# Performance work log

Hardware: AMD Instinct MI355X
Metric: run time of the kernel (lower is better)

The kernel has to match this reference:

```python
import math
import jax, jax.numpy as jnp
from jax import lax
import numpy as np

D_MODEL = 1024
BATCH = 4
SEQ = 8192
DEPTH = 2
DEC_BATCH = 16
DEC_SEQ = 4096

HEAD_DIM = 64
GW = D_MODEL // 4
N_HEADS = GW // HEAD_DIM
MLA_Q_RANK = D_MODEL // 4
MLA_KV_RANK = D_MODEL // 8
MLA_NOPE_DIM = HEAD_DIM
MLA_ROPE_DIM = HEAD_DIM // 2
MLA_V_DIM = HEAD_DIM
ROPE_BASE = 10000.0
ATTN_BLOCK = 128
GRID_W = 64
NA_KH_MAX = 8
NA_KW = 16
NA_QROWS = 2
NA_QCOL = 16
NA_KCOL = 32
HG_CHUNK = 32
RW_W_RANK = 64
RW_A_RANK = 64
RW_G_RANK = 128
RW_DECAY_SCALE = math.exp(-0.5)
RW_GN_EPS = 64e-5
N_EXPERTS = 16
D_EXPERT = 512
CAPACITY = 2
D_PLE = 256
ALPHA = (2 * DEPTH) ** 0.25
BETA = (8 * DEPTH) ** -0.25
A_COLS = MLA_Q_RANK + MLA_KV_RANK + MLA_ROPE_DIM
B_COLS = 3 * GW
C_COLS = 5 * GW
D_COLS = 3 * GW + 2 * RW_W_RANK + 2 * RW_A_RANK + RW_G_RANK
D_IN = A_COLS + B_COLS + C_COLS + D_COLS
F32 = jnp.float32


def _split(z, widths):
    return jnp.split(z, np.cumsum(widths)[:-1].tolist(), axis=-1)


def _rmsnorm(x, g, eps=1e-6):
    xf = x.astype(F32)
    y = xf * lax.rsqrt(jnp.mean(xf * xf, axis=-1, keepdims=True) + eps)
    return (y * g.astype(F32)).astype(x.dtype)


def _layernorm(x, g, b, eps=1e-5):
    xf = x.astype(F32)
    mu = jnp.mean(xf, axis=-1, keepdims=True)
    var = jnp.mean(jnp.square(xf - mu), axis=-1, keepdims=True)
    return ((xf - mu) * lax.rsqrt(var + eps) * g.astype(F32) + b.astype(F32)).astype(x.dtype)


def _rope(x, cos, sin):
    xf = x.astype(F32)
    x1, x2 = jnp.split(xf, 2, axis=-1)
    return jnp.concatenate([x1 * cos - x2 * sin, x1 * sin + x2 * cos], axis=-1).astype(x.dtype)


def _bidir(fwd, bwd):
    return jnp.stack([fwd, jnp.flip(bwd, axis=1)])


def _merge_dirs(o):
    return o[0] + jnp.flip(o[1], axis=1)


def _heads(t):
    return t.reshape(t.shape[:-1] + (N_HEADS, HEAD_DIM))


def _mla(zA, gq, gkv, wuq, wuk, wuv):
    B, N, _ = zA.shape
    cq, ckv, kr = _split(zA, (MLA_Q_RANK, MLA_KV_RANK, MLA_ROPE_DIM))
    q = (_rmsnorm(cq, gq) @ wuq).reshape(B, N, N_HEADS, MLA_NOPE_DIM + MLA_ROPE_DIM)
    q_nope, q_rope = q[..., :MLA_NOPE_DIM], q[..., MLA_NOPE_DIM:]
    ckv = _rmsnorm(ckv, gkv)
    k_nope = (ckv @ wuk).reshape(B, N, N_HEADS, MLA_NOPE_DIM)
    v = (ckv @ wuv).reshape(B, N, N_HEADS, MLA_V_DIM)
    inv_freq = ROPE_BASE ** (-jnp.arange(0, MLA_ROPE_DIM, 2, dtype=F32) / MLA_ROPE_DIM)
    ang = jnp.arange(N, dtype=F32)[:, None] * inv_freq[None, :]
    cos, sin = jnp.cos(ang), jnp.sin(ang)
    q_rope = _rope(q_rope, cos[:, None, :], sin[:, None, :])
    k_rope = _rope(kr, cos, sin)
    scale = (MLA_NOPE_DIM + MLA_ROPE_DIM) ** -0.5
    nb = N // ATTN_BLOCK
    qn = q_nope.reshape(B, nb, ATTN_BLOCK, N_HEADS, MLA_NOPE_DIM).transpose(1, 0, 2, 3, 4)
    qr = q_rope.reshape(B, nb, ATTN_BLOCK, N_HEADS, MLA_ROPE_DIM).transpose(1, 0, 2, 3, 4)

    def block(args):
        qn_b, qr_b = args
        s = (jnp.einsum('bqhd,bkhd->bhqk', qn_b, k_nope)
             + jnp.einsum('bqhr,bkr->bhqk', qr_b, k_rope)).astype(F32) * scale
        pr = jax.nn.softmax(s, axis=-1).astype(v.dtype)
        return jnp.einsum('bhqk,bkhd->bqhd', pr, v)

    o = lax.map(block, (qn, qr))
    return o.transpose(1, 0, 2, 3, 4).reshape(B, N, N_HEADS * MLA_V_DIM)


def _neighbourhood_attention(zB, bias):
    B, N, _ = zB.shape
    rows = N // GRID_W
    kh = min(NA_KH_MAX, rows)
    kbh = min(kh + NA_QROWS - 1, rows)
    n_rb = rows // NA_QROWS
    n_cb = GRID_W // NA_QCOL
    q, k, v = _split(zB, (GW, GW, GW))
    grid = lambda t: t.reshape(B, rows, GRID_W, N_HEADS, HEAD_DIM)
    q = grid(q * (HEAD_DIM ** -0.5)).reshape(B, rows, n_cb, NA_QCOL, N_HEADS, HEAD_DIM)
    qcol = np.arange(n_cb)[:, None] * NA_QCOL + np.arange(NA_QCOL)[None, :]
    kstart = np.clip(np.arange(n_cb) * NA_QCOL - NA_KW // 2, 0, GRID_W - NA_KCOL)
    kcol = kstart[:, None] + np.arange(NA_KCOL)[None, :]
    k = grid(k)[:, :, kcol]
    v = grid(v)[:, :, kcol]
    cstart = np.clip(qcol - NA_KW // 2, 0, GRID_W - NA_KW)
    col_ok = (kcol[:, None, :] >= cstart[..., None]) & (kcol[:, None, :] < cstart[..., None] + NA_KW)
    dcol = np.clip(kcol[:, None, :] - qcol[..., None] + NA_KW - 1, 0, 2 * NA_KW - 2)

    def row_block(rb):
        qrow = rb * NA_QROWS + jnp.arange(NA_QROWS)
        rstart = jnp.clip(qrow - kh // 2, 0, rows - kh)
        k0 = jnp.clip(rstart[0], 0, rows - kbh)
        krow = k0 + jnp.arange(kbh)
        row_ok = (krow[None, :] >= rstart[:, None]) & (krow[None, :] < rstart[:, None] + kh)
        drow = jnp.clip(krow[None, :] - qrow[:, None] + NA_KH_MAX - 1, 0, 2 * NA_KH_MAX - 2)
        q_b = lax.dynamic_slice_in_dim(q, rb * NA_QROWS, NA_QROWS, axis=1)
        k_b = lax.dynamic_slice_in_dim(k, k0, kbh, axis=1)
        v_b = lax.dynamic_slice_in_dim(v, k0, kbh, axis=1)
        s = jnp.einsum('bicuhd,bjcwhd->bhciujw', q_b, k_b).astype(F32)
        s = s + bias[:, drow[None, :, None, :, None], dcol[:, None, :, None, :]].astype(F32)
        mask = row_ok[None, :, None, :, None] & col_ok[:, None, :, None, :]
        s = jnp.where(mask, s, -jnp.inf)
        pr = jax.nn.softmax(s.reshape(s.shape[:-2] + (kbh * NA_KCOL,)), axis=-1)
        pr = pr.reshape(s.shape).astype(v.dtype)
        return jnp.einsum('bhciujw,bjcwhd->bicuhd', pr, v_b)

    o = lax.map(row_block, jnp.arange(n_rb))
    return o.transpose(1, 0, 2, 3, 4, 5, 6).reshape(B, N, GW)


def _hgrn2(zC, lb, gnorm):
    B, N, _ = zC.shape
    L = HG_CHUNK
    nc = N // L
    zf = zC.astype(F32)
    q, f_fw, f_bw, i_in, g = _split(zf, (GW,) * 5)
    lb = lb.astype(F32)
    f_fw = lb[0] + (1.0 - lb[0]) * jax.nn.sigmoid(f_fw)
    f_bw = lb[1] + (1.0 - lb[1]) * jax.nn.sigmoid(f_bw)

    def chunked(t):
        return _heads(t).reshape(2, B, nc, L, N_HEADS, HEAD_DIM).transpose(2, 0, 1, 4, 3, 5)

    qs = chunked(_bidir(q, q))
    ks = chunked(_bidir(1.0 - f_fw, 1.0 - f_bw))
    vs = chunked(_bidir(i_in, i_in))
    gs = chunked(_bidir(jnp.log(f_fw), jnp.log(f_bw)))
    tri = np.tril(np.ones((L, L), dtype=bool))[:, :, None]

    def step(S, inp):
        qc, kc, vc, gc = inp
        b = jnp.cumsum(gc, axis=-2)
        o_inter = jnp.einsum('zbhtd,zbhdv->zbhtv', qc * jnp.exp(b), S)
        diff = b[..., :, None, :] - b[..., None, :, :]
        dec = jnp.exp(jnp.where(tri, diff, -jnp.inf))
        att = jnp.einsum('zbhtd,zbhsd,zbhtsd->zbhts', qc, kc, dec)
        o = o_inter + jnp.einsum('zbhts,zbhsv->zbhtv', att, vc)
        bl = b[..., -1:, :]
        S = (jnp.exp(bl)[..., 0, :, None] * S
             + jnp.einsum('zbhsd,zbhsv->zbhdv', kc * jnp.exp(bl - b), vc))
        return S, o

    S0 = jnp.zeros((2, B, N_HEADS, HEAD_DIM, HEAD_DIM), F32)
    _, o = lax.scan(step, S0, (qs, ks, vs, gs))
    o = o.transpose(1, 2, 0, 4, 3, 5).reshape(2, B, N, N_HEADS, HEAD_DIM)
    o = _rmsnorm(_merge_dirs(o), gnorm.reshape(N_HEADS, HEAD_DIM)).reshape(B, N, GW)
    return (o * jax.nn.silu(g)).astype(zC.dtype)


def _rwkv7(zD, mu, w0, w_up, a0, a_up, g_up, k_k, k_a, r_k, ln_w, ln_b):
    B, N, _ = zD.shape
    zf = zD.astype(F32)
    mu = mu.astype(F32)
    zp = jnp.pad(zf, ((0, 0), (1, 1), (0, 0)))
    zf = zf + mu[0] * (zp[:, :-2] - zf) + mu[1] * (zp[:, 2:] - zf)
    r, k, v, wdf, wdb, adf, adb, gd = _split(
        zf, (GW, GW, GW, RW_W_RANK, RW_W_RANK, RW_A_RANK, RW_A_RANK, RW_G_RANK))
    w0, w_up, a0, a_up = w0.astype(F32), w_up.astype(F32), a0.astype(F32), a_up.astype(F32)
    dec_f = jnp.exp(-RW_DECAY_SCALE * jax.nn.sigmoid(w0[0] + jnp.tanh(wdf) @ w_up[0]))
    dec_b = jnp.exp(-RW_DECAY_SCALE * jax.nn.sigmoid(w0[1] + jnp.tanh(wdb) @ w_up[1]))
    a_f = jax.nn.sigmoid(a0[0] + adf @ a_up[0])
    a_b = jax.nn.sigmoid(a0[1] + adb @ a_up[1])
    g = jax.nn.sigmoid(gd) @ g_up.astype(F32)
    r, k, v = _heads(r), _heads(k), _heads(v)
    dec_f, dec_b, a_f, a_b = _heads(dec_f), _heads(dec_b), _heads(a_f), _heads(a_b)
    kk = k * k_k.astype(F32).reshape(N_HEADS, HEAD_DIM)
    kk = kk / jnp.maximum(jnp.sqrt(jnp.sum(kk * kk, axis=-1, keepdims=True)), 1e-12)
    ka = k_a.astype(F32).reshape(N_HEADS, HEAD_DIM)
    kt_f = k * (1.0 + (a_f - 1.0) * ka)
    kt_b = k * (1.0 + (a_b - 1.0) * ka)
    tm = lambda t: t.transpose(2, 0, 1, 3, 4)
    xs = (tm(_bidir(r, r)), tm(_bidir(dec_f, dec_b)), tm(_bidir(kk, kk)),
          tm(_bidir(a_f, a_b)), tm(_bidir(kt_f, kt_b)), tm(_bidir(v, v)))

    def step(S, inp):
        r_t, w_t, kk_t, a_t, k_t, v_t = inp
        sa = jnp.einsum('zbhvk,zbhk->zbhv', S, -kk_t)
        S = (S * w_t[..., None, :] + sa[..., :, None] * (kk_t * a_t)[..., None, :]
             + v_t[..., :, None] * k_t[..., None, :])
        return S, jnp.einsum('zbhvk,zbhk->zbhv', S, r_t)

    S0 = jnp.zeros((2, B, N_HEADS, HEAD_DIM, HEAD_DIM), F32)
    _, o = lax.scan(step, S0, xs)
    o = _merge_dirs(o.transpose(1, 2, 0, 3, 4))
    o = _layernorm(o, ln_w.reshape(N_HEADS, HEAD_DIM), ln_b.reshape(N_HEADS, HEAD_DIM), RW_GN_EPS)
    bonus = jnp.sum(r * k * r_k.astype(F32).reshape(N_HEADS, HEAD_DIM), axis=-1, keepdims=True) * v
    return ((o + bonus).reshape(B, N, GW) * g).astype(zD.dtype)


def _expert_choice_ffn(x, w_router, w1, w3, w2):
    B, N, D = x.shape
    T = B * N
    xt = x.reshape(T, D)
    aff = jax.nn.softmax((xt @ w_router).astype(F32), axis=-1)
    cap = CAPACITY * T // N_EXPERTS
    gate, idx = lax.top_k(aff.T, cap)

    def body(y, e_in):
# ... rest of the reference not shown
```

## Files before the change

### kernel.hip

```cpp
#include <hip/hip_runtime.h>
#include <hip/hip_cooperative_groups.h>
#include <cstdio>
#include <cmath>
#include <cstring>
namespace cg = cooperative_groups;

typedef unsigned short u16;
using bf16x8 = __attribute__((ext_vector_type(8))) short;
using f32x4 = __attribute__((ext_vector_type(4))) float;
using f32x16 = __attribute__((ext_vector_type(16))) float;

#define REP_INPROJ 0
#define REP_ATTN 0
#define REP_NA 0
#define REP_SCAN 0
#define REP_MOE1 0
#define REP_MOE2 0
#define REP_SYNC 0
#define REP_MIX 0
#define REP_GEMMS 0
#define DI __device__ __forceinline__
#define NTHR 256
#define T_ALL 98304
#define T_SUB 32768
// ... 196 lines not shown
#pragma unroll
    for (int i = 0; i < 4; i++)
      __builtin_amdgcn_global_load_lds((const unsigned*)(bp[i] + k0), (unsigned*)(B + wid * 1024 + i * 4096), 16, 0, 0);
    if constexpr (AF32) {
#pragma unroll
      for (int i = 0; i < 8; i++) raf[i] = *(const float4*)(apf[i] + k0);
    } else {
#pragma unroll
      for (int i = 0; i < 4; i++)
        __builtin_amdgcn_global_load_lds((const unsigned*)(aph[i] + k0), (unsigned*)(A + wid * 1024 + i * 4096), 16, 0, 0);
    }
  };
  auto astore = [&](int buf) {
    if constexpr (AF32) {
      char* A = lds + buf * G_STAGE;
#pragma unroll
      for (int i = 0; i < 8; i++) asm volatile("" : "+v"(raf[i].x), "+v"(raf[i].y), "+v"(raf[i].z), "+v"(raf[i].w));
#pragma unroll
      for (int i = 0; i < 8; i++)
        *(uint2*)(A + afoff + i * 2048) = make_uint2(pack2(raf[i].x, raf[i].y), pack2(raf[i].z, raf[i].w));
    }
  };
  const int abase = (wr * 64 + fr) * 128, bbase = 16384 + (wc * 64 + fr) * 128;
  const int sw0 = ((fq) ^ (fr >> 1)) * 16, sw1 = ((4 + fq) ^ (fr >> 1)) * 16;

  const int nk = K >> 6;
  issue(0, 0);
  astore(0);
  __syncthreads();
  for (int kt = 0; kt < nk; kt++) {
    if (kt + 1 < nk) issue((kt + 1) & 1, (kt + 1) << 6);
    __builtin_amdgcn_sched_barrier(0);
    const char* S = lds + (kt & 1) * G_STAGE;
#pragma unroll
    for (int kk = 0; kk < 2; kk++) {
      const int sw = kk ? sw1 : sw0;
      bf16x8 af[4], bfr[4];
#pragma unroll
      for (int m = 0; m < 4; m++) af[m] = *(const bf16x8*)(S + abase + m * 2048 + sw);
#pragma unroll
      for (int n = 0; n < 4; n++) bfr[n] = *(const bf16x8*)(S + bbase + n * 2048 + sw);
#pragma unroll
      for (int m = 0; m < 4; m++)
#pragma unroll
        for (int n = 0; n < 4; n++) acc[m][n] = __builtin_amdgcn_mfma_f32_16x16x32_bf16(bfr[n], af[m], acc[m][n], 0, 0, 0);
    }
    __builtin_amdgcn_sched_barrier(0);
    if (kt + 1 < nk) astore((kt + 1) & 1);
    __syncthreads();
  }
  epi(acc, wr * 64 + fr, wc * 64 + fq * 4);
}

#define EPI_LOOP(...)                                    \
  _Pragma("unroll") for (int m = 0; m < 4; m++)          \
  _Pragma("unroll") for (int n = 0; n < 4; n++) {        \
    const int row = rbase + m * 16;                      \
    const int col = cbase + n * 16;                      \
    const f32x4 v = acc[m][n];                           \
    __VA_ARGS__                                          \
  }

DI void st_bf4(u16* dst, f32x4 v) { *(uint2*)dst = make_uint2(pack2(v[0], v[1]), pack2(v[2], v[3])); }

DI const float* xin_row(const Params& p, int l, int tg) {
  if (l == 0) return tg < 32768 ? p.x_prompt + (size_t)tg * 1024 : p.x_sample + (size_t)(tg - 32768) * 1024;
  return p.out + (size_t)tg * 1024;
}

DI void phase_inproj(const Params& p, int l, int tok0, char* lds, int bid, int nb, int tid) {
  const int NT = 29, MT = T_SUB / 128;
  for (int it = 0;; it++) {
    int nt, mt;
    if (!xcd_tile(it, bid, nb, MT, NT, mt, nt)) break;
    int m0 = mt * 128, n0 = nt * 128;
    auto rowfn = [&](int r) -> const void* { return p.xb + (size_t)(tok0 + m0 + r) * 1024; };
    u16* z = p.z;
    auto epi = [&](f32x4(&acc)[4][4], int rbase, int cbase) {
      EPI_LOOP({
        int c = n0 + col;
        if (c < ZLD) st_bf4(z + (size_t)(m0 + row) * ZLD + c, v);
      })
    };
    gemm_tile<false>(rowfn, p.w_in_t + ((size_t)l * 3712 + n0) * 1024, 1024, epi, lds, tid);
  }
}

DI void phase_prep(const Params& p, int l, int N, int bid, int nb, int tid) {
  const int lane = tid & 63, wv = tid >> 6;
  const float* gq = p.mla_gq + l * 256;
  const float* gkv = p.mla_gkv + l * 128;
  const float* lb = p.lb + l * 512;
  const float* mu0 = p.rw_mu + (size_t)l * 2 * 1152;
  const float* mu1 = mu0 + 1152;
  const float* k_k = p.rw_kk + l * 256;
  const float* r_k = p.rw_rk + l * 256;
  for (int t = bid * 4 + wv; t < T_SUB; t += nb * 4) {
    u16* zr = p.z + (size_t)t * ZLD;
    const int n = t & (N - 1);
    {
      uint2 raw = *(const uint2*)(zr + lane * 4);
      float v0 = blo(raw.x), v1 = bhi(raw.x), v2 = blo(raw.y), v3 = bhi(raw.y);
      float ss = wave_sum(v0 * v0 + v1 * v1 + v2 * v2 + v3 * v3);
      float ri = rsqrtf(ss * (1.f / 256.f) + 1e-6f);
      const float* g = gq + lane * 4;
      *(uint2*)(p.cqn + (size_t)t * 256 + lane * 4) =
          make_uint2(pack2(v0 * ri * g[0], v1 * ri * g[1]), pack2(v2 * ri * g[2], v3 * ri * g[3]));
    }
    {
      unsigned raw = *(const unsigned*)(zr + 256 + lane * 2);
      float v0 = blo(raw), v1 = bhi(raw);
      float ss = wave_sum(v0 * v0 + v1 * v1);
      float ri = rsqrtf(ss * (1.f / 128.f) + 1e-6f);
      *(unsigned*)(p.ckvn + (size_t)t * 128 + lane * 2) = pack2(v0 * ri * gkv[lane * 2], v1 * ri * gkv[lane * 2 + 1]);
    }
    if (lane < 16) {
      float x1 = bf2f(zr[384 + lane]), x2 = bf2f(zr[400 + lane]);
      float c = p.ropec[n * 16 + lane], s = p.ropes[n * 16 + lane];
      u16 k1 = f2bf(x1 * c - x2 * s), k2 = f2bf(x1 * s + x2 * c);
      u16* kb = p.Kb + (size_t)t * 384;
#pragma unroll
      for (int h = 0; h < 4; h++) {
        kb[h * 96 + 64 + lane] = k1;
        kb[h * 96 + 80 + lane] = k2;
      }
    }
    {
      uint4* ptr = (uint4*)(zr + ZC_OFF + 256 + lane * 8);
      uint4 raw = *ptr;
      const float* lbp = lb + lane * 8;
      unsigned w[4] = {raw.x, raw.y, raw.z, raw.w};
#pragma unroll
      for (int j = 0; j < 4; j++) {
        float a = blo(w[j]), b = bhi(w[j]);
        float la = lbp[2 * j], lb2 = lbp[2 * j + 1];
        a = la + (1.f - la) * sigm(a);
        b = lb2 + (1.f - lb2) * sigm(b);
        w[j] = pack2(a, b);
      }
      *ptr = make_uint4(w[0], w[1], w[2], w[3]);
    }
    {
      const u16* zd = zr + ZD_OFF;
      const bool hp = n > 0, hn = n < N - 1;
      float rr[4], kx[4], vx[4];
#pragma unroll
      for (int part = 0; part < 3; part++) {
        int c = part * 256 + lane * 4;
        uint2 cur = *(const uint2*)(zd + c);
        uint2 prv = hp ? *(const uint2*)(zd - ZLD + c) : make_uint2(0, 0);
        uint2 nxt = hn ? *(const uint2*)(zd + ZLD + c) : make_uint2(0, 0);
        float cz[4] = {blo(cur.x), bhi(cur.x), blo(cur.y), bhi(cur.y)};
        float pz[4] = {blo(prv.x), bhi(prv.x), blo(prv.y), bhi(prv.y)};
        float nz[4] = {blo(nxt.x), bhi(nxt.x), blo(nxt.y), bhi(nxt.y)};
#pragma unroll
        for (int j = 0; j < 4; j++) {
          float o = cz[j] + mu0[c + j] * (pz[j] - cz[j]) + mu1[c + j] * (nz[j] - cz[j]);
          if (part == 0) rr[j] = o;
          if (part == 1) kx[j] = o;
          if (part == 2) vx[j] = o;
        }
      }
      int c4 = lane * 4;
      *(uint2*)(p.rs + (size_t)t * 256 + c4) = make_uint2(pack2(rr[0], rr[1]), pack2(rr[2], rr[3]));
      *(uint2*)(p.ks + (size_t)t * 256 + c4) = make_uint2(pack2(kx[0], kx[1]), pack2(kx[2], kx[3]));
      *(uint2*)(p.vs + (size_t)t * 256 + c4) = make_uint2(pack2(vx[0], vx[1]), pack2(vx[2], vx[3]));
      float kq[4], ss = 0.f, bo = 0.f;
#pragma unroll
      for (int j = 0; j < 4; j++) {
        kq[j] = kx[j] * k_k[c4 + j];
        ss += kq[j] * kq[j];
        bo += rr[j] * kx[j] * r_k[c4 + j];
      }
      ss = reduce16(ss);
      bo = reduce16(bo);
      float inv = 1.f / fmaxf(sqrtf(ss), 1e-12f);
      *(uint2*)(p.kk + (size_t)t * 256 + c4) = make_uint2(pack2(kq[0] * inv, kq[1] * inv), pack2(kq[2] * inv, kq[3] * inv));
      if ((lane & 15) == 0) p.bonus[(size_t)t * 4 + (lane >> 4)] = bo;
#pragma unroll
      for (int i = 0; i < 6; i++) {
        int c = 768 + lane + 64 * i;
        float cz = bf2f(zd[c]);
        float pz = hp ? bf2f(zd[c - ZLD]) : 0.f;
        float nz = hn ? bf2f(zd[c + ZLD]) : 0.f;
        float o = cz + mu0[c] * (pz - cz) + mu1[c] * (nz - cz);
        if (i < 2) o = tanh_(o);
        else if (i >= 4) o = sigm(o);
        p.S1[(size_t)t * 384 + lane + 64 * i] = f2bf(o);
      }
    }
  }
}

DI void phase_smallgemm(const Params& p, int l, int B, int N, char* lds, int bid, int nb, int tid) {
  TileIter it{bid, nb, 0};
  const int MT = T_SUB / 128;
  {
    const int NT = 3;
    for (int itx = 0;; itx++) {
      int nt, mt;
      if (!xcd_tile(itx, bid, nb, MT, NT, mt, nt)) break;
      int m0 = mt * 128, n0 = nt * 128;
      auto rowfn = [&](int r) -> const void* { return p.cqn + (size_t)(m0 + r) * 256; };
      u16* Q = p.Q;
      auto epi = [&](f32x4(&acc)[4][4], int rbase, int cbase) {
        const float SC = 0.10206207261596577f * LOG2E;
        EPI_LOOP({ st_bf4(Q + (size_t)(m0 + row) * 384 + n0 + col, v * SC); })
      };
      gemm_tile<false>(rowfn, p.wuq_t + ((size_t)l * 384 + n0) * 256, 256, epi, lds, tid);
    }
  }
  {
    const int NT = 4;
    for (int itx = 0;; itx++) {
      int nt, mt;
      if (!xcd_tile(itx, bid, nb, MT, NT, mt, nt)) break;
      int m0 = mt * 128, n0 = nt * 128;
      auto rowfn = [&](int r) -> const void* { return p.ckvn + (size_t)(m0 + r) * 128; };
// ... 121 lines not shown
      u32x4_t o1 = {pack2(ra[0], ra[1]), pack2(ra[2], ra[3]), pack2(ra[4], ra[5]), pack2(ra[6], ra[7])};
      u32x4_t o2 = {pack2(rb[0], rb[1]), pack2(rb[2], rb[3]), pack2(rb[4], rb[5]), pack2(rb[6], rb[7])};
      qf[4] = __builtin_bit_cast(bf16x8, o1);
      qf[5] = __builtin_bit_cast(bf16x8, o2);
    }
    const u16* Kg = p.Kb + tb * 384 + h * 96;
    const u16* Vg = p.Vt + ((size_t)(b * 4 + h) * 64) * N;
    uint4 kr0, kr1, kr2, vr0, vr1;
    const int lkey = tid >> 2, lpart = tid & 3;
    const int lrow = swap23(lkey);
#define AT_GLOAD(kt_)                                                              \
  {                                                                                \
    const u16* kp_ = Kg + (size_t)((kt_) * 64 + lkey) * 384 + lpart * 24;          \
    kr0 = *(const uint4*)(kp_);                                                    \
    kr1 = *(const uint4*)(kp_ + 8);                                                \
    kr2 = *(const uint4*)(kp_ + 16);                                               \
    const u16* vp_ = Vg + (size_t)lkey * N + (kt_) * 64 + lpart * 16;              \
    vr0 = *(const uint4*)(vp_);                                                    \
    vr1 = *(const uint4*)(vp_ + 8);                                                \
  }
#define AT_LSTORE(buf_)                                                            \
  {                                                                                \
    char* Kl_ = lds + (buf_) * AT_BUF;                                             \
    char* Vl_ = Kl_ + 64 * AT_KP;                                                  \
    *(uint4*)(Kl_ + lrow * AT_KP + (lpart * 3 + 0) * 16) = kr0;                    \
    *(uint4*)(Kl_ + lrow * AT_KP + (lpart * 3 + 1) * 16) = kr1;                    \
    *(uint4*)(Kl_ + lrow * AT_KP + (lpart * 3 + 2) * 16) = kr2;                    \
    *(uint4*)(Vl_ + lkey * AT_VP + (lpart * 2 + 0) * 16) = vr0;                    \
    *(uint4*)(Vl_ + lkey * AT_VP + (lpart * 2 + 1) * 16) = vr1;                    \
  }
    f32x16 O0, O1;
#pragma unroll
    for (int i = 0; i < 16; i++) { O0[i] = 0.f; O1[i] = 0.f; }
    float mrun = -1e30f, lrun = 0.f;
    const int nt = N >> 6;
    __syncthreads();
    AT_GLOAD(0);
    AT_LSTORE(0);
    __syncthreads();
    for (int kt = 0; kt < nt; kt++) {
      if (kt + 1 < nt) AT_GLOAD(kt + 1);
      __builtin_amdgcn_sched_barrier(0);
      const char* Kl = lds + (kt & 1) * AT_BUF;
      const char* Vl = Kl + 64 * AT_KP;
      f32x16 S0, S1;
#pragma unroll
      for (int i = 0; i < 16; i++) { S0[i] = 0.f; S1[i] = 0.f; }
#pragma unroll
      for (int ks = 0; ks < 6; ks++) {
        bf16x8 a0 = *(const bf16x8*)(Kl + r * AT_KP + ks * 32 + hf * 16);
        bf16x8 a1 = *(const bf16x8*)(Kl + (32 + r) * AT_KP + ks * 32 + hf * 16);
        S0 = __builtin_amdgcn_mfma_f32_32x32x16_bf16(a0, qf[ks], S0, 0, 0, 0);
        S1 = __builtin_amdgcn_mfma_f32_32x32x16_bf16(a1, qf[ks], S1, 0, 0, 0);
      }
      float mx = S0[0];
#pragma unroll
      for (int i = 1; i < 16; i++) mx = fmaxf(mx, S0[i]);
#pragma unroll
      for (int i = 0; i < 16; i++) mx = fmaxf(mx, S1[i]);
      mx = fmaxf(mx, __shfl_xor(mx, 32));
      float mn = fmaxf(mrun, mx);
      float alpha = ex2(mrun - mn);
      mrun = mn;
      float ls = 0.f;
#pragma unroll
      for (int i = 0; i < 16; i++) {
        S0[i] = ex2(S0[i] - mn);
        S1[i] = ex2(S1[i] - mn);
        ls += S0[i] + S1[i];
      }
      lrun = lrun * alpha + ls;
#pragma unroll
      for (int i = 0; i < 16; i++) { O0[i] *= alpha; O1[i] *= alpha; }
#pragma unroll
      for (int sp = 0; sp < 4; sp++) {
        bf16x8 pb = (sp < 2) ? pack8(S0, (sp & 1) * 8) : pack8(S1, (sp & 1) * 8);
        bf16x8 v0 = *(const bf16x8*)(Vl + r * AT_VP + sp * 32 + hf * 16);
        bf16x8 v1 = *(const bf16x8*)(Vl + (32 + r) * AT_VP + sp * 32 + hf * 16);
        O0 = __builtin_amdgcn_mfma_f32_32x32x16_bf16(v0, pb, O0, 0, 0, 0);
        O1 = __builtin_amdgcn_mfma_f32_32x32x16_bf16(v1, pb, O1, 0, 0, 0);
      }
      __builtin_amdgcn_sched_barrier(0);
      if (kt + 1 < nt) AT_LSTORE((kt + 1) & 1);
      __syncthreads();
    }
    float lt = lrun + __shfl_xor(lrun, 32);
    float inv = 1.f / lt;
    u16* orow = p.cat + (tb + q) * 1024 + h * 64;
#pragma unroll
    for (int g = 0; g < 4; g++) {
      int d0 = 8 * g + 4 * hf;
      *(uint2*)(orow + d0) = make_uint2(pack2(O0[4 * g] * inv, O0[4 * g + 1] * inv), pack2(O0[4 * g + 2] * inv, O0[4 * g + 3] * inv));
      *(uint2*)(orow + 32 + d0) = make_uint2(pack2(O1[4 * g] * inv, O1[4 * g + 1] * inv), pack2(O1[4 * g + 2] * inv, O1[4 * g + 3] * inv));
    }
  }
}

DI void na_task(const Params& p, int l, int task, int N, int tid) {
  const int lane = tid & 63, head = tid >> 6, r = lane & 31, hf = lane >> 5;
  const int rows = N >> 6;
  const int nrb = rows >> 1;
  const float* bias = p.na_bias + (size_t)(l * 4 + head) * 15 * 31;
  {
    const int cb = task & 3, rb = (task >> 2) % nrb, b = (task >> 2) / nrb;
    const size_t tb = (size_t)b * N;
    const int qrow0 = rb * 2;
// ... 252 lines not shown
      for (int attempt = 0; attempt < 2 && kind < 0; attempt++) {
        const bool try_scan = (attempt == 0) == prefer_scan;
        if (try_scan) {
          if (!scan_dry) {
            const int t = (int)atomicAdd(&ctr[0], 1u);
            if (t < nscan) { kind = 0; task = t; } else scan_dry = true;
          }
        } else {
          if (!attn_dry) {
            const int t = (int)atomicAdd(&ctr[64], 1u);
            if (t < nattn + nna) { kind = 1; task = t; } else attn_dry = true;
          }
        }
      }
      s_task[0] = kind;
      s_task[1] = task;
    }
    __syncthreads();
    const int kind = s_task[0], task = s_task[1];
    __syncthreads();
    if (kind < 0) break;
    if (kind == 0) {
      if (task < nper) scan_task<true>(p, task, N, lds, tid);
      else scan_task<false>(p, task - nper, N, lds, tid);
    } else {
      if (task < nattn) attn_task(p, task, N, lds, tid);
      else na_task(p, l, task - nattn, N, tid);
    }
  }
}

DI void phase_final(const Params& p, int l, int bid, int nb, int tid) {
  const int lane = tid & 63, wv = tid >> 6, c4 = lane * 4;
  const float* gn = p.hg_gnorm + l * 256 + c4;
  const float* lw = p.rw_ln_w + l * 256 + c4;
  const float* lbb = p.rw_ln_b + l * 256 + c4;
  for (int t = bid * 4 + wv; t < T_SUB; t += nb * 4) {
    {
      uint2 a = *(const uint2*)(p.oC + (size_t)t * 256 + c4);
      uint2 bq = *(const uint2*)(p.oC + (size_t)(T_SUB + t) * 256 + c4);
      float o[4] = {blo(a.x) + blo(bq.x), bhi(a.x) + bhi(bq.x), blo(a.y) + blo(bq.y), bhi(a.y) + bhi(bq.y)};
      float ss = reduce16(o[0] * o[0] + o[1] * o[1] + o[2] * o[2] + o[3] * o[3]);
      float ri = rsqrtf(ss * (1.f / 64.f) + 1e-6f);
      uint2 gr = *(const uint2*)(p.z + (size_t)t * ZLD + ZC_OFF + 1024 + c4);
      float g[4] = {blo(gr.x), bhi(gr.x), blo(gr.y), bhi(gr.y)};
      float y[4];
#pragma unroll
      for (int j = 0; j < 4; j++) y[j] = o[j] * ri * gn[j] * (g[j] * sigm(g[j]));
      *(uint2*)(p.cat + (size_t)t * 1024 + 512 + c4) = make_uint2(pack2(y[0], y[1]), pack2(y[2], y[3]));
    }
    {
      uint2 a = *(const uint2*)(p.oD + (size_t)t * 256 + c4);
      uint2 bq = *(const uint2*)(p.oD + (size_t)(T_SUB + t) * 256 + c4);
      float o[4] = {blo(a.x) + blo(bq.x), bhi(a.x) + bhi(bq.x), blo(a.y) + blo(bq.y), bhi(a.y) + bhi(bq.y)};
      float mu = reduce16(o[0] + o[1] + o[2] + o[3]) * (1.f / 64.f);
      float d0 = o[0] - mu, d1 = o[1] - mu, d2 = o[2] - mu, d3 = o[3] - mu;
      float var = reduce16(d0 * d0 + d1 * d1 + d2 * d2 + d3 * d3) * (1.f / 64.f);
      float ri = rsqrtf(var + 64e-5f);
      float bo = p.bonus[(size_t)t * 4 + (lane >> 4)];
      uint2 vr = *(const uint2*)(p.vs + (size_t)t * 256 + c4);
      uint2 gr = *(const uint2*)(p.gD + (size_t)t * 256 + c4);
      float vv[4] = {blo(vr.x), bhi(vr.x), blo(vr.y), bhi(vr.y)};
      float g[4] = {blo(gr.x), bhi(gr.x), blo(gr.y), bhi(gr.y)};
      float dd[4] = {d0, d1, d2, d3};
      float y[4];
#pragma unroll
      for (int j = 0; j < 4; j++) y[j] = (dd[j] * ri * lw[j] + lbb[j] + bo * vv[j]) * g[j];
      *(uint2*)(p.cat + (size_t)t * 1024 + 768 + c4) = make_uint2(pack2(y[0], y[1]), pack2(y[2], y[3]));
    }
  }
}

DI void phase_wout(const Params& p, int l, int tok0, char* lds, int bid, int nb, int tid) {
  const int NT = 8, MT = T_SUB / 128;
  for (int it = 0;; it++) {
    int nt, mt;
    if (!xcd_tile(it, bid, nb, MT, NT, mt, nt)) break;
    int m0 = mt * 128, n0 = nt * 128;
    auto rowfn = [&](int r) -> const void* { return p.cat + (size_t)(m0 + r) * 1024; };
    auto epi = [&](f32x4(&acc)[4][4], int rbase, int cbase) {
      EPI_LOOP({
        int tg = tok0 + m0 + row;
        float4 xv = *(const float4*)(xin_row(p, l, tg) + n0 + col);
        float4 o = make_float4(ALPHA_F * xv.x + v[0], ALPHA_F * xv.y + v[1], ALPHA_F * xv.z + v[2], ALPHA_F * xv.w + v[3]);
        *(float4*)(p.out + (size_t)tg * 1024 + n0 + col) = o;
      })
    };
    gemm_tile<false>(rowfn, p.wout_t + ((size_t)l * 1024 + n0) * 1024, 1024, epi, lds, tid);
  }
}

template <bool ROUTER>
DI void phase_ln(const Params& p, const float* g, const float* bta, const float* wrouter, int tok0, int ntok, char* lds,
                 int bid, int nb, int tid) {
  const int lane = tid & 63, wv = tid >> 6;
  float* wl = (float*)lds;
  if (ROUTER) {
    __syncthreads();
    for (int i = tid; i < 16384; i += NTHR) {
      int k = i >> 4, e = i & 15;
      wl[e * 1024 + k] = wrouter[i];
    }
    __syncthreads();
  }
  for (int t = bid * 4 + wv; t < ntok; t += nb * 4) {
    const int tg = tok0 + t;
    float* xr = p.out + (size_t)tg * 1024;
    float4 x[4];
    float s = 0.f;
#pragma unroll
    for (int i = 0; i < 4; i++) {
      x[i] = *(const float4*)(xr + i * 256 + lane * 4);
      s += x[i].x + x[i].y + x[i].z + x[i].w;
    }
    float mu = wave_sum(s) * (1.f / 1024.f);
    float vs = 0.f;
#pragma unroll
    for (int i = 0; i < 4; i++) {
      x[i].x -= mu; x[i].y -= mu; x[i].z -= mu; x[i].w -= mu;
      vs += x[i].x * x[i].x + x[i].y * x[i].y + x[i].z * x[i].z + x[i].w * x[i].w;
    }
    float ri = rsqrtf(wave_sum(vs) * (1.f / 1024.f) + 1e-5f);
#pragma unroll
    for (int i = 0; i < 4; i++) {
      float4 gg = *(const float4*)(g + i * 256 + lane * 4);
      float4 bb = *(const float4*)(bta + i * 256 + lane * 4);
      x[i].x = x[i].x * ri * gg.x + bb.x;
      x[i].y = x[i].y * ri * gg.y + bb.y;
      x[i].z = x[i].z * ri * gg.z + bb.z;
      x[i].w = x[i].w * ri * gg.w + bb.w;
      *(float4*)(xr + i * 256 + lane * 4) = x[i];
      *(uint2*)(p.xb + (size_t)tg * 1024 + i * 256 + lane * 4) = make_uint2(pack2(x[i].x, x[i].y), pack2(x[i].z, x[i].w));
    }
    if (ROUTER) {
      float mine = 0.f;
#pragma unroll 1
      for (int e = 0; e < 16; e++) {
        float a = 0.f;
#pragma unroll
        for (int i = 0; i < 4; i++) {
          float4 w = *(const float4*)(wl + e * 1024 + i * 256 + lane * 4);
          a += x[i].x * w.x + x[i].y * w.y + x[i].z * w.z + x[i].w * w.w;
        }
        a = wave_sum(a);
        mine = (lane == e) ? a : mine;
      }
      float mx = mine;
      mx = fmaxf(mx, dpp_f<0xB1>(mx));
      mx = fmaxf(mx, dpp_f<0x4E>(mx));
      mx = fmaxf(mx, dpp_f<0x141>(mx));
      mx = fmaxf(mx, dpp_f<0x140>(mx));
      float ex = __expf(mine - mx);
      float sum = reduce16(ex);
      mine = ex / sum;
      if (lane == 0) p.inv_cnt[tg] = 0;
      if (lane < 16) {
        if (tg < 32768) p.affT[(size_t)lane * 32768 + tg] = mine;
        else p.affT[(size_t)16 * 32768 + (size_t)lane * 65536 + (tg - 32768)] = mine;
      }
    }
  }
}

DI void phase_topk(const Params& p, char* lds, int bid, int nb, int tid) {
  if (bid < 32) {
    unsigned* hist = (unsigned*)lds;
    unsigned* sh = hist + 256;
    unsigned* eqc = sh + 8;
    const int g = bid >> 4, e = bid & 15;
    const int T = g ? 65536 : 32768, cap = T >> 3;
    const int tok0 = g ? 32768 : 0;
    const float* vals = p.affT + (g ? (size_t)16 * 32768 : 0) + (size_t)e * T;
    const float4* v4 = (const float4*)vals;
    const int n4 = T >> 2;
    int* oidx = p.idx + (g ? 65536 : 0) + e * cap;
    float* ogate = p.gate + (g ? 65536 : 0) + e * cap;
    const int slot0 = (g ? 65536 : 0) + e * cap;
    unsigned prefix = 0, mask = 0;
    int remaining = cap;
    for (int pass = 0; pass < 4; pass++) {
      const int shift = 24 - 8 * pass;
      hist[tid] = 0;
      __syncthreads();
      for (int base = 0; base < n4; base += 2048) {
        float4 x[8];
#pragma unroll
        for (int u = 0; u < 8; u++) x[u] = v4[base + u * 256 + tid];
#pragma unroll
        for (int u = 0; u < 8; u++) {
          const unsigned b0 = __float_as_uint(x[u].x), b1 = __float_as_uint(x[u].y), b2 = __float_as_uint(x[u].z), b3 = __float_as_uint(x[u].w);
          if ((b0 & mask) == prefix) atomicAdd(&hist[(b0 >> shift) & 255], 1u);
          if ((b1 & mask) == prefix) atomicAdd(&hist[(b1 >> shift) & 255], 1u);
          if ((b2 & mask) == prefix) atomicAdd(&hist[(b2 >> shift) & 255], 1u);
// ... 125 lines not shown
      auto rowfn = [&](int r) -> const void* { return p.H + (size_t)(m0 + r) * 512; };
      u16* O = p.O;
      auto epi = [&](f32x4(&acc)[4][4], int rbase, int cbase) {
        EPI_LOOP({ st_bf4(O + (size_t)(m0 + row) * 1024 + n0 + col, v); })
      };
      gemm_tile<false>(rowfn, p.w2_t + ((size_t)(l * 16 + e) * 1024 + n0) * 512, 512, epi, lds, tid);
    }
  }
  {
    const int NT = 8, MT = T_ALL / 128;
    for (int itx = 0;; itx++) {
      int nt, mt;
      if (!xcd_tile(itx, bid, nb, MT, NT, mt, nt)) break;
      int m0 = mt * 128, n0 = nt * 128;
      auto rowfn = [&](int r) -> const void* {
        int tg = m0 + r;
        return tg < 32768 ? p.p_prompt + ((size_t)l * 32768 + tg) * 256 : p.p_sample + ((size_t)l * 65536 + (tg - 32768)) * 256;
      };
      auto epi = [&](f32x4(&acc)[4][4], int rbase, int cbase) {
        EPI_LOOP({ st_bf4(p.xb + (size_t)(m0 + row) * 1024 + n0 + col, v); })
      };
      gemm_tile<true>(rowfn, p.wp_t + ((size_t)l * 1024 + n0) * 256, 256, epi, lds, tid);
    }
  }
}

DI void phase_combine(const Params& p, int bid, int nb, int tid) {
  const int lane = tid & 63, wv = tid >> 6;
  u16* ub = p.H;
  for (int t = bid * 4 + wv; t < T_ALL; t += nb * 4) {
    float* xr = p.out + (size_t)t * 1024;
    float4 a[4];
#pragma unroll
    for (int i = 0; i < 4; i++) {
      float4 x = *(const float4*)(xr + i * 256 + lane * 4);
      a[i] = make_float4(x.x * ALPHA_F, x.y * ALPHA_F, x.z * ALPHA_F, x.w * ALPHA_F);
    }
    const int cnt = p.inv_cnt[t];
    for (int j = 0; j < cnt; j++) {
      const int slot = p.inv_slot[(size_t)t * 16 + j];
      const float g = p.gate[slot];
      const u16* orow = p.O + (size_t)slot * 1024;
#pragma unroll
      for (int i = 0; i < 4; i++) {
        uint2 r = *(const uint2*)(orow + i * 256 + lane * 4);
        a[i].x += g * blo(r.x);
        a[i].y += g * bhi(r.x);
        a[i].z += g * blo(r.y);
        a[i].w += g * bhi(r.y);
      }
    }
#pragma unroll
    for (int i = 0; i < 4; i++) {
      *(float4*)(xr + i * 256 + lane * 4) = a[i];
      *(uint2*)(ub + (size_t)t * 1024 + i * 256 + lane * 4) = make_uint2(pack2(a[i].x, a[i].y), pack2(a[i].z, a[i].w));
    }
  }
}

DI void phase_ple(const Params& p, int l, char* lds, int bid, int nb, int tid) {
  const int NT = 8, MT = T_ALL / 128;
  for (int it = 0;; it++) {
    int nt, mt;
    if (!xcd_tile(it, bid, nb, MT, NT, mt, nt)) break;
    int m0 = mt * 128, n0 = nt * 128;
    auto rowfn = [&](int r) -> const void* { return p.H + (size_t)(m0 + r) * 1024; };
    auto epi = [&](f32x4(&acc)[4][4], int rbase, int cbase) {
      EPI_LOOP({
        size_t o = (size_t)(m0 + row) * 1024 + n0 + col;
        float4 u = *(const float4*)(p.out + o);
        uint2 pr = *(const uint2*)(p.xb + o);
        *(float4*)(p.out + o) = make_float4(u.x + sigm(v[0]) * blo(pr.x), u.y + sigm(v[1]) * bhi(pr.x),
                                            u.z + sigm(v[2]) * blo(pr.y), u.w + sigm(v[3]) * bhi(pr.y));
      })
    };
    gemm_tile<false>(rowfn, p.wg_t + ((size_t)l * 1024 + n0) * 1024, 1024, epi, lds, tid);
  }
}

#define XB_TMO      128
#define XB_XCNT(j)  (256  + 64 * (j))
#define XB_XSUB(j)  (1280 + 64 * (j))
#define XB_XGEN(j)  (2304 + 64 * (j))
// ... 213 lines not shown
```

Baseline: 16.51 ms.

## Batch loads ahead of compute across GEMM, prep, attention, LN and MoE combine

Several phases are changed to issue memory loads earlier. The GEMM inner loop loads both k-slices of fragments before the MFMAs. Prep and final hoist per-layer constants into registers and issue all per-token loads up front, and the LN phase prefetches the next token's row. Attention replaces per-tile online-softmax rescaling with a lazy rescale that only fires when a score exceeds a threshold, and the MoE combine gathers four expert rows at a time using lane-shuffled slots and gates. Together these aim to raise memory-level parallelism and cut exp/rescale work, at the cost of more register pressure and a threshold-based softmax with different numerical behaviour.

```diff
diff --git a/kernel.hip b/kernel.hip
--- a/kernel.hip
+++ b/kernel.hip
@@ -252,19 +252,22 @@
     if (kt + 1 < nk) issue((kt + 1) & 1, (kt + 1) << 6);
     __builtin_amdgcn_sched_barrier(0);
     const char* S = lds + (kt & 1) * G_STAGE;
+    bf16x8 af[2][4], bfr[2][4];
 #pragma unroll
     for (int kk = 0; kk < 2; kk++) {
       const int sw = kk ? sw1 : sw0;
-      bf16x8 af[4], bfr[4];
-#pragma unroll
-      for (int m = 0; m < 4; m++) af[m] = *(const bf16x8*)(S + abase + m * 2048 + sw);
-#pragma unroll
-      for (int n = 0; n < 4; n++) bfr[n] = *(const bf16x8*)(S + bbase + n * 2048 + sw);
+#pragma unroll
+      for (int m = 0; m < 4; m++) af[kk][m] = *(const bf16x8*)(S + abase + m * 2048 + sw);
+#pragma unroll
+      for (int n = 0; n < 4; n++) bfr[kk][n] = *(const bf16x8*)(S + bbase + n * 2048 + sw);
+    }
+    __builtin_amdgcn_sched_barrier(0);
+#pragma unroll
+    for (int kk = 0; kk < 2; kk++)
 #pragma unroll
       for (int m = 0; m < 4; m++)
 #pragma unroll
-        for (int n = 0; n < 4; n++) acc[m][n] = __builtin_amdgcn_mfma_f32_16x16x32_bf16(bfr[n], af[m], acc[m][n], 0, 0, 0);
-    }
+        for (int n = 0; n < 4; n++) acc[m][n] = __builtin_amdgcn_mfma_f32_16x16x32_bf16(bfr[kk][n], af[kk][m], acc[m][n], 0, 0, 0);
     __builtin_amdgcn_sched_barrier(0);
     if (kt + 1 < nk) astore((kt + 1) & 1);
     __syncthreads();
@@ -307,37 +310,77 @@
 }
 
 DI void phase_prep(const Params& p, int l, int N, int bid, int nb, int tid) {
-  const int lane = tid & 63, wv = tid >> 6;
-  const float* gq = p.mla_gq + l * 256;
-  const float* gkv = p.mla_gkv + l * 128;
-  const float* lb = p.lb + l * 512;
-  const float* mu0 = p.rw_mu + (size_t)l * 2 * 1152;
-  const float* mu1 = mu0 + 1152;
-  const float* k_k = p.rw_kk + l * 256;
-  const float* r_k = p.rw_rk + l * 256;
+  const int lane = tid & 63, wv = tid >> 6, l15 = lane & 15, c4 = lane * 4;
+  float gqv[4], gkvv[2], lbv[8], m0[12], m1[12], m0s[6], m1s[6], kkc[4], rkc[4];
+  {
+    const float* mu0 = p.rw_mu + (size_t)l * 2 * 1152;
+    const float* mu1 = mu0 + 1152;
+#pragma unroll
+    for (int j = 0; j < 4; j++) {
+      gqv[j] = p.mla_gq[l * 256 + c4 + j];
+      kkc[j] = p.rw_kk[l * 256 + c4 + j];
+      rkc[j] = p.rw_rk[l * 256 + c4 + j];
+    }
+    gkvv[0] = p.mla_gkv[l * 128 + lane * 2];
+    gkvv[1] = p.mla_gkv[l * 128 + lane * 2 + 1];
+#pragma unroll
+    for (int j = 0; j < 8; j++) lbv[j] = p.lb[l * 512 + lane * 8 + j];
+#pragma unroll
+    for (int part = 0; part < 3; part++)
+#pragma unroll
+      for (int j = 0; j < 4; j++) {
+        m0[part * 4 + j] = mu0[part * 256 + c4 + j];
+        m1[part * 4 + j] = mu1[part * 256 + c4 + j];
+      }
+#pragma unroll
+    for (int i = 0; i < 6; i++) {
+      m0s[i] = mu0[768 + lane + 64 * i];
+      m1s[i] = mu1[768 + lane + 64 * i];
+    }
+  }
   for (int t = bid * 4 + wv; t < T_SUB; t += nb * 4) {
     u16* zr = p.z + (size_t)t * ZLD;
     const int n = t & (N - 1);
+    const bool hp = n > 0, hn = n < N - 1;
+    const u16* zd = zr + ZD_OFF;
+    const u16* zdp = zd - (hp ? ZLD : 0);
+    const u16* zdn = zd + (hn ? ZLD : 0);
+    const uint2 raw_cq = *(const uint2*)(zr + c4);
+    const unsigned raw_ckv = *(const unsigned*)(zr + 256 + lane * 2);
+    const u16 kr1 = zr[384 + l15], kr2 = zr[400 + l15];
+    const float rc = p.ropec[n * 16 + l15], rsn = p.ropes[n * 16 + l15];
+    uint4* fptr = (uint4*)(zr + ZC_OFF + 256 + lane * 8);
+    const uint4 raw_f = *fptr;
+    uint2 cur[3], prv[3], nxt[3];
+#pragma unroll
+    for (int part = 0; part < 3; part++) {
+      cur[part] = *(const uint2*)(zd + part * 256 + c4);
+      prv[part] = *(const uint2*)(zdp + part * 256 + c4);
+      nxt[part] = *(const uint2*)(zdn + part * 256 + c4);
+    }
+    u16 sc[6], sp[6], sn[6];
+#pragma unroll
+    for (int i = 0; i < 6; i++) {
+      sc[i] = zd[768 + lane + 64 * i];
+      sp[i] = zdp[768 + lane + 64 * i];
+      sn[i] = zdn[768 + lane + 64 * i];
+    }
     {
-      uint2 raw = *(const uint2*)(zr + lane * 4);
-      float v0 = blo(raw.x), v1 = bhi(raw.x), v2 = blo(raw.y), v3 = bhi(raw.y);
+      float v0 = blo(raw_cq.x), v1 = bhi(raw_cq.x), v2 = blo(raw_cq.y), v3 = bhi(raw_cq.y);
       float ss = wave_sum(v0 * v0 + v1 * v1 + v2 * v2 + v3 * v3);
       float ri = rsqrtf(ss * (1.f / 256.f) + 1e-6f);
-      const float* g = gq + lane * 4;
-      *(uint2*)(p.cqn + (size_t)t * 256 + lane * 4) =
-          make_uint2(pack2(v0 * ri * g[0], v1 * ri * g[1]), pack2(v2 * ri * g[2], v3 * ri * g[3]));
+      *(uint2*)(p.cqn + (size_t)t * 256 + c4) =
+          make_uint2(pack2(v0 * ri * gqv[0], v1 * ri * gqv[1]), pack2(v2 * ri * gqv[2], v3 * ri * gqv[3]));
     }
     {
-      unsigned raw = *(const unsigned*)(zr + 256 + lane * 2);
-      float v0 = blo(raw), v1 = bhi(raw);
+      float v0 = blo(raw_ckv), v1 = bhi(raw_ckv);
       float ss = wave_sum(v0 * v0 + v1 * v1);
       float ri = rsqrtf(ss * (1.f / 128.f) + 1e-6f);
-      *(unsigned*)(p.ckvn + (size_t)t * 128 + lane * 2) = pack2(v0 * ri * gkv[lane * 2], v1 * ri * gkv[lane * 2 + 1]);
+      *(unsigned*)(p.ckvn + (size_t)t * 128 + lane * 2) = pack2(v0 * ri * gkvv[0], v1 * ri * gkvv[1]);
     }
     if (lane < 16) {
-      float x1 = bf2f(zr[384 + lane]), x2 = bf2f(zr[400 + lane]);
-      float c = p.ropec[n * 16 + lane], s = p.ropes[n * 16 + lane];
-      u16 k1 = f2bf(x1 * c - x2 * s), k2 = f2bf(x1 * s + x2 * c);
+      float x1 = bf2f(kr1), x2 = bf2f(kr2);
+      u16 k1 = f2bf(x1 * rc - x2 * rsn), k2 = f2bf(x1 * rsn + x2 * rc);
       u16* kb = p.Kb + (size_t)t * 384;
 #pragma unroll
       for (int h = 0; h < 4; h++) {
@@ -346,64 +389,54 @@
       }
     }
     {
-      uint4* ptr = (uint4*)(zr + ZC_OFF + 256 + lane * 8);
-      uint4 raw = *ptr;
-      const float* lbp = lb + lane * 8;
-      unsigned w[4] = {raw.x, raw.y, raw.z, raw.w};
+      unsigned w[4] = {raw_f.x, raw_f.y, raw_f.z, raw_f.w};
 #pragma unroll
       for (int j = 0; j < 4; j++) {
-        float a = blo(w[j]), b = bhi(w[j]);
-        float la = lbp[2 * j], lb2 = lbp[2 * j + 1];
+        float a = blo(w[j]), bq = bhi(w[j]);
+        float la = lbv[2 * j], lb2 = lbv[2 * j + 1];
         a = la + (1.f - la) * sigm(a);
-        b = lb2 + (1.f - lb2) * sigm(b);
-        w[j] = pack2(a, b);
-      }
-      *ptr = make_uint4(w[0], w[1], w[2], w[3]);
+        bq = lb2 + (1.f - lb2) * sigm(bq);
+        w[j] = pack2(a, bq);
+      }
+      *fptr = make_uint4(w[0], w[1], w[2], w[3]);
     }
     {
-      const u16* zd = zr + ZD_OFF;
-      const bool hp = n > 0, hn = n < N - 1;
       float rr[4], kx[4], vx[4];
 #pragma unroll
       for (int part = 0; part < 3; part++) {
-        int c = part * 256 + lane * 4;
-        uint2 cur = *(const uint2*)(zd + c);
-        uint2 prv = hp ? *(const uint2*)(zd - ZLD + c) : make_uint2(0, 0);
-        uint2 nxt = hn ? *(const uint2*)(zd + ZLD + c) : make_uint2(0, 0);
-        float cz[4] = {blo(cur.x), bhi(cur.x), blo(cur.y), bhi(cur.y)};
-        float pz[4] = {blo(prv.x), bhi(prv.x), blo(prv.y), bhi(prv.y)};
-        float nz[4] = {blo(nxt.x), bhi(nxt.x), blo(nxt.y), bhi(nxt.y)};
+        float cz[4] = {blo(cur[part].x), bhi(cur[part].x), blo(cur[part].y), bhi(cur[part].y)};
+        float pz[4] = {blo(prv[part].x), bhi(prv[part].x), blo(prv[part].y), bhi(prv[part].y)};
+        float nz[4] = {blo(nxt[part].x), bhi(nxt[part].x), blo(nxt[part].y), bhi(nxt[part].y)};
 #pragma unroll
         for (int j = 0; j < 4; j++) {
-          float o = cz[j] + mu0[c + j] * (pz[j] - cz[j]) + mu1[c + j] * (nz[j] - cz[j]);
+          float pzz = hp ? pz[j] : 0.f, nzz = hn ? nz[j] : 0.f;
+          float o = cz[j] + m0[part * 4 + j] * (pzz - cz[j]) + m1[part * 4 + j] * (nzz - cz[j]);
           if (part == 0) rr[j] = o;
           if (part == 1) kx[j] = o;
           if (part == 2) vx[j] = o;
         }
       }
-      int c4 = lane * 4;
       *(uint2*)(p.rs + (size_t)t * 256 + c4) = make_uint2(pack2(rr[0], rr[1]), pack2(rr[2], rr[3]));
       *(uint2*)(p.ks + (size_t)t * 256 + c4) = make_uint2(pack2(kx[0], kx[1]), pack2(kx[2], kx[3]));
       *(uint2*)(p.vs + (size_t)t * 256 + c4) = make_uint2(pack2(vx[0], vx[1]), pack2(vx[2], vx[3]));
       float kq[4], ss = 0.f, bo = 0.f;
 #pragma unroll
       for (int j = 0; j < 4; j++) {
-        kq[j] = kx[j] * k_k[c4 + j];
+        kq[j] = kx[j] * kkc[j];
         ss += kq[j] * kq[j];
-        bo += rr[j] * kx[j] * r_k[c4 + j];
+        bo += rr[j] * kx[j] * rkc[j];
       }
       ss = reduce16(ss);
       bo = reduce16(bo);
       float inv = 1.f / fmaxf(sqrtf(ss), 1e-12f);
       *(uint2*)(p.kk + (size_t)t * 256 + c4) = make_uint2(pack2(kq[0] * inv, kq[1] * inv), pack2(kq[2] * inv, kq[3] * inv));
-      if ((lane & 15) == 0) p.bonus[(size_t)t * 4 + (lane >> 4)] = bo;
+      if (l15 == 0) p.bonus[(size_t)t * 4 + (lane >> 4)] = bo;
 #pragma unroll
       for (int i = 0; i < 6; i++) {
-        int c = 768 + lane + 64 * i;
-        float cz = bf2f(zd[c]);
-        float pz = hp ? bf2f(zd[c - ZLD]) : 0.f;
-        float nz = hn ? bf2f(zd[c + ZLD]) : 0.f;
-        float o = cz + mu0[c] * (pz - cz) + mu1[c] * (nz - cz);
+        float cz = bf2f(sc[i]);
+        float pz = hp ? bf2f(sp[i]) : 0.f;
+        float nz = hn ? bf2f(sn[i]) : 0.f;
+        float o = cz + m0s[i] * (pz - cz) + m1s[i] * (nz - cz);
         if (i < 2) o = tanh_(o);
         else if (i >= 4) o = sigm(o);
         p.S1[(size_t)t * 384 + lane + 64 * i] = f2bf(o);
@@ -591,7 +624,7 @@
     f32x16 O0, O1;
 #pragma unroll
     for (int i = 0; i < 16; i++) { O0[i] = 0.f; O1[i] = 0.f; }
-    float mrun = -1e30f, lrun = 0.f;
+    float mrun = 0.f, lrun = 0.f;
     const int nt = N >> 6;
     __syncthreads();
     AT_GLOAD(0);
@@ -603,8 +636,11 @@
       const char* Kl = lds + (kt & 1) * AT_BUF;
       const char* Vl = Kl + 64 * AT_KP;
       f32x16 S0, S1;
-#pragma unroll
-      for (int i = 0; i < 16; i++) { S0[i] = 0.f; S1[i] = 0.f; }
+      {
+        const float nm = -mrun;
+#pragma unroll
+        for (int i = 0; i < 16; i++) { S0[i] = nm; S1[i] = nm; }
+      }
 #pragma unroll
       for (int ks = 0; ks < 6; ks++) {
         bf16x8 a0 = *(const bf16x8*)(Kl + r * AT_KP + ks * 32 + hf * 16);
@@ -612,25 +648,31 @@
         S0 = __builtin_amdgcn_mfma_f32_32x32x16_bf16(a0, qf[ks], S0, 0, 0, 0);
         S1 = __builtin_amdgcn_mfma_f32_32x32x16_bf16(a1, qf[ks], S1, 0, 0, 0);
       }
-      float mx = S0[0];
-#pragma unroll
-      for (int i = 1; i < 16; i++) mx = fmaxf(mx, S0[i]);
-#pragma unroll
-      for (int i = 0; i < 16; i++) mx = fmaxf(mx, S1[i]);
-      mx = fmaxf(mx, __shfl_xor(mx, 32));
-      float mn = fmaxf(mrun, mx);
-      float alpha = ex2(mrun - mn);
-      mrun = mn;
+      float mx = fmaxf(S0[0], S1[0]);
+#pragma unroll
+      for (int i = 1; i < 16; i++) mx = fmaxf(mx, fmaxf(S0[i], S1[i]));
+      if (__any((mx > 12.f) || (kt == 0))) {
+        const float mq = fmaxf(mx, __shfl_xor(mx, 32));
+        const float shift = (kt == 0) ? mq : ((mq > 12.f) ? mq : 0.f);
+        const float sc = (kt == 0) ? 1.f : ex2(-shift);
+        mrun += shift;
+        lrun *= sc;
+#pragma unroll
+        for (int i = 0; i < 16; i++) {
+          S0[i] -= shift;
+          S1[i] -= shift;
+          O0[i] *= sc;
+          O1[i] *= sc;
+        }
+      }
       float ls = 0.f;
 #pragma unroll
       for (int i = 0; i < 16; i++) {
-        S0[i] = ex2(S0[i] - mn);
-        S1[i] = ex2(S1[i] - mn);
+        S0[i] = ex2(S0[i]);
+        S1[i] = ex2(S1[i]);
         ls += S0[i] + S1[i];
       }
-      lrun = lrun * alpha + ls;
-#pragma unroll
-      for (int i = 0; i < 16; i++) { O0[i] *= alpha; O1[i] *= alpha; }
+      lrun += ls;
 #pragma unroll
       for (int sp = 0; sp < 4; sp++) {
         bf16x8 pb = (sp < 2) ? pack8(S0, (sp & 1) * 8) : pack8(S1, (sp & 1) * 8);
@@ -949,34 +991,38 @@
 
 DI void phase_final(const Params& p, int l, int bid, int nb, int tid) {
   const int lane = tid & 63, wv = tid >> 6, c4 = lane * 4;
-  const float* gn = p.hg_gnorm + l * 256 + c4;
-  const float* lw = p.rw_ln_w + l * 256 + c4;
-  const float* lbb = p.rw_ln_b + l * 256 + c4;
+  float gn[4], lw[4], lbb[4];
+#pragma unroll
+  for (int j = 0; j < 4; j++) {
+    gn[j] = p.hg_gnorm[l * 256 + c4 + j];
+    lw[j] = p.rw_ln_w[l * 256 + c4 + j];
+    lbb[j] = p.rw_ln_b[l * 256 + c4 + j];
+  }
   for (int t = bid * 4 + wv; t < T_SUB; t += nb * 4) {
+    const uint2 ca = *(const uint2*)(p.oC + (size_t)t * 256 + c4);
+    const uint2 cb = *(const uint2*)(p.oC + (size_t)(T_SUB + t) * 256 + c4);
+    const uint2 cg = *(const uint2*)(p.z + (size_t)t * ZLD + ZC_OFF + 1024 + c4);
+    const uint2 da = *(const uint2*)(p.oD + (size_t)t * 256 + c4);
+    const uint2 db = *(const uint2*)(p.oD + (size_t)(T_SUB + t) * 256 + c4);
+    const float bo = p.bonus[(size_t)t * 4 + (lane >> 4)];
+    const uint2 vr = *(const uint2*)(p.vs + (size_t)t * 256 + c4);
+    const uint2 gr = *(const uint2*)(p.gD + (size_t)t * 256 + c4);
     {
-      uint2 a = *(const uint2*)(p.oC + (size_t)t * 256 + c4);
-      uint2 bq = *(const uint2*)(p.oC + (size_t)(T_SUB + t) * 256 + c4);
-      float o[4] = {blo(a.x) + blo(bq.x), bhi(a.x) + bhi(bq.x), blo(a.y) + blo(bq.y), bhi(a.y) + bhi(bq.y)};
+      float o[4] = {blo(ca.x) + blo(cb.x), bhi(ca.x) + bhi(cb.x), blo(ca.y) + blo(cb.y), bhi(ca.y) + bhi(cb.y)};
       float ss = reduce16(o[0] * o[0] + o[1] * o[1] + o[2] * o[2] + o[3] * o[3]);
       float ri = rsqrtf(ss * (1.f / 64.f) + 1e-6f);
-      uint2 gr = *(const uint2*)(p.z + (size_t)t * ZLD + ZC_OFF + 1024 + c4);
-      float g[4] = {blo(gr.x), bhi(gr.x), blo(gr.y), bhi(gr.y)};
+      float g[4] = {blo(cg.x), bhi(cg.x), blo(cg.y), bhi(cg.y)};
       float y[4];
 #pragma unroll
       for (int j = 0; j < 4; j++) y[j] = o[j] * ri * gn[j] * (g[j] * sigm(g[j]));
       *(uint2*)(p.cat + (size_t)t * 1024 + 512 + c4) = make_uint2(pack2(y[0], y[1]), pack2(y[2], y[3]));
     }
     {
-      uint2 a = *(const uint2*)(p.oD + (size_t)t * 256 + c4);
-      uint2 bq = *(const uint2*)(p.oD + (size_t)(T_SUB + t) * 256 + c4);
-      float o[4] = {blo(a.x) + blo(bq.x), bhi(a.x) + bhi(bq.x), blo(a.y) + blo(bq.y), bhi(a.y) + bhi(bq.y)};
+      float o[4] = {blo(da.x) + blo(db.x), bhi(da.x) + bhi(db.x), blo(da.y) + blo(db.y), bhi(da.y) + bhi(db.y)};
       float mu = reduce16(o[0] + o[1] + o[2] + o[3]) * (1.f / 64.f);
       float d0 = o[0] - mu, d1 = o[1] - mu, d2 = o[2] - mu, d3 = o[3] - mu;
       float var = reduce16(d0 * d0 + d1 * d1 + d2 * d2 + d3 * d3) * (1.f / 64.f);
       float ri = rsqrtf(var + 64e-5f);
-      float bo = p.bonus[(size_t)t * 4 + (lane >> 4)];
-      uint2 vr = *(const uint2*)(p.vs + (size_t)t * 256 + c4);
-      uint2 gr = *(const uint2*)(p.gD + (size_t)t * 256 + c4);
       float vv[4] = {blo(vr.x), bhi(vr.x), blo(vr.y), bhi(vr.y)};
       float g[4] = {blo(gr.x), bhi(gr.x), blo(gr.y), bhi(gr.y)};
       float dd[4] = {d0, d1, d2, d3};
@@ -1020,16 +1066,25 @@
     }
     __syncthreads();
   }
+  float4 x[4], xn[4];
+  {
+    const int t0 = bid * 4 + wv;
+#pragma unroll
+    for (int i = 0; i < 4; i++)
+      x[i] = (t0 < ntok) ? *(const float4*)(p.out + (size_t)(tok0 + t0) * 1024 + i * 256 + lane * 4) : make_float4(0.f, 0.f, 0.f, 0.f);
+  }
   for (int t = bid * 4 + wv; t < ntok; t += nb * 4) {
     const int tg = tok0 + t;
     float* xr = p.out + (size_t)tg * 1024;
-    float4 x[4];
+    {
+      const int tn = t + nb * 4;
+#pragma unroll
+      for (int i = 0; i < 4; i++)
+        xn[i] = (tn < ntok) ? *(const float4*)(p.out + (size_t)(tok0 + tn) * 1024 + i * 256 + lane * 4) : make_float4(0.f, 0.f, 0.f, 0.f);
+    }
     float s = 0.f;
 #pragma unroll
-    for (int i = 0; i < 4; i++) {
-      x[i] = *(const float4*)(xr + i * 256 + lane * 4);
-      s += x[i].x + x[i].y + x[i].z + x[i].w;
-    }
+    for (int i = 0; i < 4; i++) s += x[i].x + x[i].y + x[i].z + x[i].w;
     float mu = wave_sum(s) * (1.f / 1024.f);
     float vs = 0.f;
 #pragma unroll
@@ -1076,6 +1131,8 @@
         else p.affT[(size_t)16 * 32768 + (size_t)lane * 65536 + (tg - 32768)] = mine;
       }
     }
+#pragma unroll
+    for (int i = 0; i < 4; i++) x[i] = xn[i];
   }
 }
 
@@ -1267,23 +1324,33 @@
     float* xr = p.out + (size_t)t * 1024;
     float4 a[4];
 #pragma unroll
-    for (int i = 0; i < 4; i++) {
-      float4 x = *(const float4*)(xr + i * 256 + lane * 4);
-      a[i] = make_float4(x.x * ALPHA_F, x.y * ALPHA_F, x.z * ALPHA_F, x.w * ALPHA_F);
-    }
+    for (int i = 0; i < 4; i++) a[i] = *(const float4*)(xr + i * 256 + lane * 4);
     const int cnt = p.inv_cnt[t];
-    for (int j = 0; j < cnt; j++) {
-      const int slot = p.inv_slot[(size_t)t * 16 + j];
-      const float g = p.gate[slot];
-      const u16* orow = p.O + (size_t)slot * 1024;
-#pragma unroll
-      for (int i = 0; i < 4; i++) {
-        uint2 r = *(const uint2*)(orow + i * 256 + lane * 4);
-        a[i].x += g * blo(r.x);
-        a[i].y += g * bhi(r.x);
-        a[i].z += g * blo(r.y);
-        a[i].w += g * bhi(r.y);
-      }
+    const int myslot = p.inv_slot[(size_t)t * 16 + (lane & 15)];
+    const float mygate = ((lane & 15) < cnt) ? p.gate[myslot] : 0.f;
+#pragma unroll
+    for (int i = 0; i < 4; i++) a[i] = make_float4(a[i].x * ALPHA_F, a[i].y * ALPHA_F, a[i].z * ALPHA_F, a[i].w * ALPHA_F);
+    for (int j0 = 0; j0 < cnt; j0 += 4) {
+      uint2 r[4][4];
+      float g[4];
+#pragma unroll
+      for (int jj = 0; jj < 4; jj++) {
+        const int j = (j0 + jj < cnt) ? (j0 + jj) : j0;
+        const int slot = __shfl(myslot, j);
+        g[jj] = (j0 + jj < cnt) ? __shfl(mygate, j) : 0.f;
+        const u16* orow = p.O + (size_t)slot * 1024 + lane * 4;
+#pragma unroll
+        for (int i = 0; i < 4; i++) r[jj][i] = *(const uint2*)(orow + i * 256);
+      }
+#pragma unroll
+      for (int jj = 0; jj < 4; jj++)
+#pragma unroll
+        for (int i = 0; i < 4; i++) {
+          a[i].x += g[jj] * blo(r[jj][i].x);
+          a[i].y += g[jj] * bhi(r[jj][i].x);
+          a[i].z += g[jj] * blo(r[jj][i].y);
+          a[i].w += g[jj] * bhi(r[jj][i].y);
+        }
     }
 #pragma unroll
     for (int i = 0; i < 4; i++) {
```

New measurement: 15.36 ms. -7.0%, faster.
